# Kernel optimization log

Measured on AMD Instinct MI355X. Metric: run time of the kernel, lower is better.

## Reference

```python
"""One inference step of a hybrid decoder trunk (DEPTH layers), run for a prompt group and a sample group with the same weights.

Layer (pre-RMSNorm, plain residual adds):
  h = x + 1/2 * SwiGLU_1(rms(x))                              # macaron half-step FFN before mixing
  u = rms(h); one combined projection u @ w_in -> columns partitioned into
      GLA {q,k,v,r, low-rank alpha}, retention {q,k,v,g}, branch gates {gate_gla, gate_ret}
  GLA branch: h_t = diag(alpha_t) h_{t-1} + k_t^T v_t, o_t = q_t h_t, alpha = sigmoid(.)^(1/16)
  retention branch: S_t = gamma_h S_{t-1} + k_t^T v_t, o_t = q_t S_t, rotary on q/k, gamma_h = 1 - 2^(-5-h)
  both: per-head RMS group norm, swish output gate, chunkwise-recurrent evaluation (exact per-token causality)
  merge: mix = sigmoid(gate_gla) * (o_gla @ w_out[:V_A]) + sigmoid(gate_ret) * (o_ret @ w_out[V_A:])
  h = h + mix; h = h + 1/2 * SwiGLU_2(rms(h))                  # macaron half-step FFN after mixing
  h = h + (p_i @ w_ple_proj) * sigmoid(rms(h) @ w_ple_gate)    # per-layer input embedding
final RMSNorm.

Inputs:  x_prompt (BATCH, SEQ, D_MODEL), x_sample (DEC_BATCH, DEC_SEQ, D_MODEL),
         state_gla (DEPTH, DEC_BATCH, N_HEADS_A, DK_A, DV_A), state_ret (DEPTH, DEC_BATCH, N_HEADS_R, DK_R, DV_R),
         p_prompt (DEPTH, BATCH, SEQ, D_PLE), p_sample (DEPTH, DEC_BATCH, DEC_SEQ, D_PLE), weights.
Outputs: (y_prompt (BATCH, SEQ, D_MODEL), y_sample (DEC_BATCH, DEC_SEQ, D_MODEL),
          new_state_gla_prompt (DEPTH, BATCH, N_HEADS_A, DK_A, DV_A), new_state_ret_prompt (DEPTH, BATCH, N_HEADS_R, DK_R, DV_R),
          new_state_gla_sample (DEPTH, DEC_BATCH, N_HEADS_A, DK_A, DV_A), new_state_ret_sample (DEPTH, DEC_BATCH, N_HEADS_R, DK_R, DV_R))
"""
import jax, jax.numpy as jnp
from jax import lax
import numpy as np

D_MODEL = 1024
BATCH = 8
SEQ = 2048
DEPTH = 1
DEC_BATCH = 128
DEC_SEQ = 4
PAST_LEN = 16384

N_HEADS_A = 4
DK_A = D_MODEL // 16
DV_A = D_MODEL // 8
LOW_RANK = 16
GATE_TAU = 16.0
N_HEADS_R = 4
DK_R = D_MODEL // 16
DV_R = D_MODEL // 8
ROPE_BASE = 10000.0
QK_A = N_HEADS_A * DK_A
V_A = N_HEADS_A * DV_A
QK_R = N_HEADS_R * DK_R
V_R = N_HEADS_R * DV_R
D_FF = ((8 * D_MODEL // 3) + 127) // 128 * 128
D_PLE = 256
CHUNK = 64
EPS = 1e-6
IN_SPLITS = (QK_A, QK_A, V_A, V_A, QK_R, QK_R, V_R, V_R, LOW_RANK, D_MODEL, D_MODEL)
IN_COLS = sum(IN_SPLITS)


def _split_points():
    return [int(c) for c in np.cumsum(IN_SPLITS)[:-1]]


def _ret_log_decay():
    h = jnp.arange(N_HEADS_R, dtype=jnp.float32)
    return jnp.log1p(-jnp.exp2(-5.0 - h))


def rmsnorm(x, w):
    xf = x.astype(jnp.float32)
    y = xf * lax.rsqrt(jnp.mean(xf * xf, axis=-1, keepdims=True) + EPS)
    return (y * w).astype(x.dtype)


def group_rmsnorm(o, w, dtype):
    B, T, H, dv = o.shape
    y = o * lax.rsqrt(jnp.mean(o * o, axis=-1, keepdims=True) + EPS)
    return (y * w.reshape(H, dv)).reshape(B, T, H * dv).astype(dtype)


def swiglu(x, w_in, w_out):
    a, b = jnp.split(x @ w_in, 2, axis=-1)
    return (jax.nn.silu(a) * b) @ w_out


def rotary(x, pos):
    d = x.shape[-1]
    half = d // 2
    freq = ROPE_BASE ** (-jnp.arange(half, dtype=jnp.float32) / half)
    ang = pos.astype(jnp.float32)[:, None] * freq[None, :]
    cos = jnp.cos(ang)[None, :, None, :]
    sin = jnp.sin(ang)[None, :, None, :]
    x1 = x[..., :half].astype(jnp.float32)
    x2 = x[..., half:].astype(jnp.float32)
    return jnp.concatenate([x1 * cos - x2 * sin, x1 * sin + x2 * cos], axis=-1).astype(x.dtype)


def gated_linear_scan(q, k, v, log_decay, s0, chunk):
    """Chunkwise evaluation of h_t = diag(exp(g_t)) h_{t-1} + k_t^T v_t, o_t = q_t h_t.
    q, k: (B, T, H, dk); v: (B, T, H, dv); log_decay: (B, T, H, dk) or (B, T, H, 1); s0: (B, H, dk, dv).
    Returns o (B, T, H, dv) float32 and final state (B, H, dk, dv) float32."""
    B, T, H, dk = q.shape
    dv = v.shape[-1]
    dg = log_decay.shape[-1]
    n = T // chunk

    def to_chunks(a):
        return a.astype(jnp.float32).reshape(B, n, chunk, H, a.shape[-1]).transpose(1, 0, 3, 2, 4)

    causal = jnp.tril(jnp.ones((chunk, chunk), dtype=bool))[:, :, None]

    def step(s, inp):
        qc, kc, vc, gc = inp
        b = jnp.cumsum(gc, axis=2)
        b_last = b[:, :, -1:, :]
        diff = b[:, :, :, None, :] - b[:, :, None, :, :]
        decay = jnp.exp(jnp.where(causal, diff, -jnp.inf))
        if dg == 1:
            scores = jnp.einsum('bhid,bhjd->bhij', qc, kc) * decay[..., 0]
        else:
            scores = jnp.einsum('bhid,bhjd,bhijd->bhij', qc, kc, decay)
        o = jnp.einsum('bhij,bhjv->bhiv', scores, vc) + jnp.einsum('bhid,bhdv->bhiv', qc * jnp.exp(b), s)
        s_new = jnp.exp(b_last)[:, :, 0, :, None] * s + jnp.einsum('bhjd,bhjv->bhdv', kc * jnp.exp(b_last - b), vc)
        return s_new, o

    s_final, o = lax.scan(step, s0.astype(jnp.float32),
                          (to_chunks(q), to_chunks(k), to_chunks(v), to_chunks(log_decay)))
    o = o.transpose(1, 0, 3, 2, 4).reshape(B, T, H, dv)
    return o, s_final


def trunk_layer(x, p, s_gla0, s_ret0, pos,
                norm_ffn1, w_ffn1_in, w_ffn1_out, norm_mix, w_in, w_alpha_up, b_alpha,
                gn_gla, gn_ret, w_out, norm_ffn2, w_ffn2_in, w_ffn2_out,
                norm_ple, w_ple_gate, w_ple_proj):
    B, T, _ = x.shape
    chunk = CHUNK if T % CHUNK == 0 else T
    h = x + 0.5 * swiglu(rmsnorm(x, norm_ffn1), w_ffn1_in, w_ffn1_out)
    u = rmsnorm(h, norm_mix)
    qa, ka, va, ra, qr, kr, vr, gr, a_low, gate_a, gate_r = jnp.split(u @ w_in, _split_points(), axis=-1)
    qa = qa.reshape(B, T, N_HEADS_A, DK_A) * (DK_A ** -0.5)
    ka = ka.reshape(B, T, N_HEADS_A, DK_A)
    va = va.reshape(B, T, N_HEADS_A, DV_A)
    log_alpha = jax.nn.log_sigmoid((a_low @ w_alpha_up + b_alpha).astype(jnp.float32)) / GATE_TAU
    log_alpha = log_alpha.reshape(B, T, N_HEADS_A, DK_A)
    oa, s_gla = gated_linear_scan(qa, ka, va, log_alpha, s_gla0, chunk)
    oa = group_rmsnorm(oa, gn_gla, x.dtype) * jax.nn.silu(ra)
    qr = rotary(qr.reshape(B, T, N_HEADS_R, DK_R), pos)
    kr = rotary(kr.reshape(B, T, N_HEADS_R, DK_R), pos) * (DK_R ** -0.5)
    vr = vr.reshape(B, T, N_HEADS_R, DV_R)
    log_gamma = jnp.broadcast_to(_ret_log_decay()[None, None, :, None], (B, T, N_HEADS_R, 1))
    orr, s_ret = gated_linear_scan(qr, kr, vr, log_gamma, s_ret0, chunk)
    orr = group_rmsnorm(orr, gn_ret, x.dtype) * jax.nn.silu(gr)
    mix = jax.nn.sigmoid(gate_a) * (oa @ w_out[:V_A]) + jax.nn.sigmoid(gate_r) * (orr @ w_out[V_A:])
    h = h + mix
    h = h + 0.5 * swiglu(rmsnorm(h, norm_ffn2), w_ffn2_in, w_ffn2_out)
    h = h + (p @ w_ple_proj) * jax.nn.sigmoid(rmsnorm(h, norm_ple) @ w_ple_gate)
    return h, s_gla, s_ret


def setup_inputs(seed: int = 0) -> dict:
    key = jax.random.key(seed)
    ks = jax.random.split(key, 24)
    f32 = jnp.float32
    nrm = lambda k, shape, s: jax.random.normal(k, shape, f32) * s
    gain = lambda k, n: 1.0 + 0.02 * jax.random.normal(k, (DEPTH, n), f32)
    return {
        "x_prompt": nrm(ks[0], (BATCH, SEQ, D_MODEL), 1.0),
        "x_sample": nrm(ks[1], (DEC_BATCH, DEC_SEQ, D_MODEL), 1.0),
        "state_gla": nrm(ks[2], (DEPTH, DEC_BATCH, N_HEADS_A, DK_A, DV_A), 0.5),
        "state_ret": nrm(ks[3], (DEPTH, DEC_BATCH, N_HEADS_R, DK_R, DV_R), 0.5),
        "p_prompt": nrm(ks[4], (DEPTH, BATCH, SEQ, D_PLE), 1.0),
        "p_sample": nrm(ks[5], (DEPTH, DEC_BATCH, DEC_SEQ, D_PLE), 1.0),
        "norm_ffn1": gain(ks[6], D_MODEL),
        "w_ffn1_in": nrm(ks[7], (DEPTH, D_MODEL, 2 * D_FF), D_MODEL ** -0.5),
        "w_ffn1_out": nrm(ks[8], (DEPTH, D_FF, D_MODEL), D_FF ** -0.5),
        "norm_mix": gain(ks[9], D_MODEL),
        "w_in": nrm(ks[10], (DEPTH, D_MODEL, IN_COLS), D_MODEL ** -0.5),
        "w_alpha_up": nrm(ks[11], (DEPTH, LOW_RANK, QK_A), LOW_RANK ** -0.5),
        "b_alpha": nrm(ks[12], (DEPTH, QK_A), 0.01),
        "gn_gla": gain(ks[13], V_A),
        "gn_ret": gain(ks[14], V_R),
        "w_out": nrm(ks[15], (DEPTH, V_A + V_R, D_MODEL), (V_A + V_R) ** -0.5),
        "norm_ffn2": gain(ks[16], D_MODEL),
        "w_ffn2_in": nrm(ks[17], (DEPTH, D_MODEL, 2 * D_FF), D_MODEL ** -0.5),
        "w_ffn2_out": nrm(ks[18], (DEPTH, D_FF, D_MODEL), D_FF ** -0.5),
        "norm_ple": gain(ks[19], D_MODEL),
        "w_ple_gate": nrm(ks[20], (DEPTH, D_MODEL, D_MODEL), D_MODEL ** -0.5),
        "w_ple_proj": nrm(ks[21], (DEPTH, D_PLE, D_MODEL), D_PLE ** -0.5),
        "norm_final": 1.0 + 0.02 * jax.random.normal(ks[22], (D_MODEL,), f32),
    }


def reference(x_prompt, x_sample, state_gla, state_ret, p_prompt, p_sample,
              norm_ffn1, w_ffn1_in, w_ffn1_out, norm_mix, w_in, w_alpha_up, b_alpha,
              gn_gla, gn_ret, w_out, norm_ffn2, w_ffn2_in, w_ffn2_out,
              norm_ple, w_ple_gate, w_ple_proj, norm_final):
    Bp, Tp, _ = x_prompt.shape
    Bs, Ts, _ = x_sample.shape
    pos_prompt = jnp.arange(Tp, dtype=jnp.int32)
    pos_sample = PAST_LEN + jnp.arange(Ts, dtype=jnp.int32)
    hp, hs = x_prompt, x_sample
    gla_p, ret_p, gla_s, ret_s = [], [], [], []
    for i in range(DEPTH):
        w = (norm_ffn1[i], w_ffn1_in[i], w_ffn1_out[i], norm_mix[i], w_in[i], w_alpha_up[i], b_alpha[i],
             gn_gla[i], gn_ret[i], w_out[i], norm_ffn2[i], w_ffn2_in[i], w_ffn2_out[i],
             norm_ple[i], w_ple_gate[i], w_ple_proj[i])
        zero_gla = jnp.zeros((Bp, N_HEADS_A, DK_A, DV_A), jnp.float32)
        zero_ret = jnp.zeros((Bp, N_HEADS_R, DK_R, DV_R), jnp.float32)
        hp, sa_p, sr_p = trunk_layer(hp, p_prompt[i], zero_gla, zero_ret, pos_prompt, *w)
        hs, sa_s, sr_s = trunk_layer(hs, p_sample[i], state_gla[i], state_ret[i], pos_sample, *w)
        gla_p.append(sa_p.astype(state_gla.dtype))
        ret_p.append(sr_p.astype(state_ret.dtype))
        gla_s.append(sa_s.astype(state_gla.dtype))
        ret_s.append(sr_s.astype(state_ret.dtype))
    y_prompt = rmsnorm(hp, norm_final)
    y_sample = rmsnorm(hs, norm_final)
    return (y_prompt, y_sample, jnp.stack(gla_p), jnp.stack(ret_p), jnp.stack(gla_s), jnp.stack(ret_s))
```

## Files before the change

kernel.hip:

```cpp
#include <hip/hip_runtime.h>
#include <hip/hip_cooperative_groups.h>
#include <cstdio>
#include <cstdint>
namespace cg = cooperative_groups;
#ifndef MK_SINGLE
#define MK_SINGLE 1
#endif
constexpr int MP = 16384, MS = 512, MT = MP + MS, DM = 1024, FF = 2816, NQKV = 3328, DPLE = 256, WIN_N = 5136;
namespace pg8 {
#define PG8_LAS __attribute__((address_space(3)))
typedef unsigned short bf16_t;
typedef short bf16x8 __attribute__((ext_vector_type(8)));
typedef float f32x4 __attribute__((ext_vector_type(4)));
typedef unsigned u32x4 __attribute__((ext_vector_type(4)));
constexpr int BM = 256, BK = 64, HALF = 128, HTB = HALF * BK * 2  , STAGE_BYTES = 8 * HTB, NXCD = 8, WGM = 8;

__host__ __device__ __forceinline__ int lds_byte(int r, int c) { const int st = (r >> 4) * 2 + (c >> 5), rr = r & 15, cc = c & 31, ob = rr * 64 + cc * 2; return st * 1024 + (ob ^ (((ob >> 9) & 1) << 5)); }
__host__ __device__ __forceinline__ void stage_rc(int b, int& R, int& C) { const int st = b / 1024, sb = b % 1024, swz = sb ^ (((sb >> 9) & 1) << 5); R = (st >> 1) * 16 + swz / 64; C = (st & 1) * 32 + (swz % 64) / 2; }
__host__ __device__ __forceinline__ int perm32(int rho) { const int n = rho >> 4, i = rho & 15; return 8 * (i >> 2) + 4 * n + (i & 3); }

struct Unit { int pm, pn; };
struct Gemm { const bf16_t* A; const bf16_t* Bt; int M, N, K, lda, ldb; };

struct StaticOrder {
// ... 199 lines not shown
            PG8_LDA(At, 0, 1); PG8_STAGE(PG8_SA(0, 0), a2, voffA);
            PG8_BAR; PG8_WAIT_L(0); PG8_MMA(1, 0, At, B0); PG8_BAR; PG8_SCHED;
            PG8_STAGE(PG8_SB(0, 1), b2 + hstepB, voffB);
            PG8_WAIT_V(6); PG8_BAR; PG8_MMA(1, 1, At, B1); PG8_BAR;
            PG8_LDB(B0, 1, 0); PG8_SCHED; PG8_LDA(At, 1, 0); PG8_STAGE(PG8_SA(0, 1), a2 + hstepA, voffA);
            PG8_WAIT_L(8); PG8_BAR; PG8_WAIT_L(0); PG8_MMA(0, 0, At, B0); PG8_BAR; PG8_SCHED;
            PG8_LDB(B1, 1, 1); PG8_STAGE(PG8_SB(1, 0), b3, voffB);
            PG8_BAR; PG8_WAIT_L(0); PG8_MMA(0, 1, At, B1); PG8_BAR;
            PG8_LDA(At, 1, 1); PG8_STAGE(PG8_SA(1, 0), a3, voffA);
            PG8_BAR; PG8_WAIT_L(0); PG8_MMA(1, 0, At, B0); PG8_BAR; PG8_SCHED;
            PG8_STAGE(PG8_SB(1, 1), b3 + hstepB, voffB);
            PG8_WAIT_V(6); PG8_BAR; PG8_MMA(1, 1, At, B1); PG8_BAR;
            }
        }
        if constexpr (ALIGN_EPI) { if (wr == 0) PG8_BAR; }
        if constexpr (!Epi::AFTER_DRAIN) { E(acc, cur, wr, wc, fr, fq); S.done(cur); }
        if (!has_next) break;
#pragma unroll
        for (int a = 0; a < 2; ++a)
#pragma unroll
            for (int b = 0; b < 2; ++b)
#pragma unroll
                for (int m = 0; m < 4; ++m)
#pragma unroll
                    for (int n = 0; n < 2; ++n) acc[a][b][m][n] = (f32x4){0.f, 0.f, 0.f, 0.f};
        cur = nxt; cA = nA; cB = nB; ++ui;
        if constexpr (ALIGN_EPI) { if (wr == 1) PG8_BAR; }
    }
    PG8_WAIT_V(0);
    if constexpr (!ALIGN_EPI) { if (wr == 0) PG8_BAR; }
    PG8_BAR;
    if constexpr (Epi::AFTER_DRAIN) { E.fused(acc, cur, wr, wc, fr, fq, lds, wid, lane); S.done(cur); }
#undef PG8_SA
#undef PG8_SB
#undef PG8_STAGE
#undef PG8_LDA
#undef PG8_LDB
#undef PG8_MMA
#undef PG8_WAIT_V
#undef PG8_WAIT_L
#undef PG8_BAR
#undef PG8_SCHED
}
}

constexpr int NWAVES = 8;
constexpr size_t MiB = 1u << 20, HMiB = 1u << 19;
constexpr size_t WS_W1T = 1 * MiB, WS_W1OT = 12 * MiB, WS_WQKVT = 17 * MiB + HMiB, WS_WGAT = 24 * MiB, WS_WGRT = 26 * MiB, WS_WOT = 28 * MiB, WS_W2T = 30 * MiB, WS_W2OT = 41 * MiB,
                 WS_WPGT = 46 * MiB + HMiB, WS_WPPT = 48 * MiB + HMiB;
constexpr size_t WS_XN = 49 * MiB, WS_XN2 = 82 * MiB, WS_QK = 115 * MiB, WS_V = 148 * MiB, WS_RG = 181 * MiB, WS_AL = 214 * MiB, WS_G = 115 * MiB;
constexpr size_t WS_RP1 = 230 * MiB + HMiB, WS_RP2 = WS_RP1 + MiB + MiB / 4, WS_RP3 = WS_RP2 + MiB + MiB / 4, WS_COS = WS_RP3 + MiB + MiB / 4, WS_SIN = WS_COS + HMiB, WS_PBF = WS_SIN + HMiB, WS_END = WS_PBF + 9 * MiB;
static_assert(WS_END <= 256 * MiB, "d_ws map");
static_assert(WS_G + (size_t)MT * FF * 2 <= WS_AL, "G overlays QK|V|RG only");
constexpr size_t OUT_YS = (size_t)MP * DM, OUT_GP = OUT_YS + (size_t)MS * DM, OUT_RP = OUT_GP + 262144, OUT_GS = OUT_RP + 262144, OUT_RS = OUT_GS + 4194304;
constexpr int LDS_BYTES = 147456, RING_BYTES = 131072;

#define LAS __attribute__((address_space(3)))
typedef unsigned short bf16;
typedef unsigned v4u __attribute__((ext_vector_type(4)));
typedef float f32x4 __attribute__((ext_vector_type(4)));
typedef short bf16x8 __attribute__((ext_vector_type(8)));
#define LDS_WAIT() asm volatile("s_waitcnt lgkmcnt(0)" ::: "memory")
__device__ __forceinline__ unsigned f2bf(float f) { unsigned u = __builtin_bit_cast(unsigned, f); return (u + 0x7fffu + ((u >> 16) & 1u)) >> 16; }
__device__ __forceinline__ unsigned pk2(float lo, float hi) { return f2bf(lo) | (f2bf(hi) << 16); }
__device__ __forceinline__ float bf2f(unsigned short v) { return __uint_as_float((unsigned)v << 16); }
__device__ __forceinline__ float wave_sum(float v) {
#pragma unroll
    for (int o = 1; o < 64; o <<= 1) v += __shfl_xor(v, o);
    return v;
}
static __device__ const float ROPE_FREQ[32] = {1.000000000e+00f, 7.498942614e-01f, 5.623413324e-01f, 4.216965139e-01f, 3.162277639e-01f, 2.371373773e-01f, 1.778279394e-01f, 1.333521307e-01f, 1.000000015e-01f, 7.498941571e-02f, 5.623413250e-02f, 4.216965288e-02f, 3.162277490e-02f, 2.371373773e-02f, 1.778279431e-02f, 1.333521493e-02f, 9.999999776e-03f, 7.498941850e-03f, 5.623413250e-03f, 4.216964822e-03f, 3.162277630e-03f, 2.371373586e-03f, 1.778279431e-03f, 1.333521446e-03f, 1.000000047e-03f, 7.498942432e-04f, 5.623413017e-04f, 4.216965172e-04f, 3.162277571e-04f, 2.371373703e-04f, 1.778279402e-04f, 1.333521504e-04f};
__device__ __forceinline__ float ret_lg(int h) { return h == 0 ? -0.0317486983145803f : h == 1 ? -0.015748356968139168f : h == 2 ? -0.007843177461025893f : -0.003913899321136329f; }

struct Args { const float* in[23]; float* out; unsigned char* ws; int ph_lo, ph_hi; };

__device__ __forceinline__ void p0_item(const float* W, int N, int k0, int n0, bf16* WT, int K, int drow0, const float* sc, LAS float* scr, int lane) {
#pragma unroll 8
    for (int i = 0; i < 32; ++i) { const int kk = 2 * i + (lane >> 5); float v = W[(size_t)(k0 + kk) * N + n0 + (lane & 31)]; if (sc) v *= sc[k0 + kk]; scr[kk * 33 + (lane & 31)] = v; }
    LDS_WAIT(); asm volatile("" ::: "memory");
    const int c = lane & 7;
#pragma unroll
    for (int j = 0; j < 4; ++j) { const int n = (lane >> 3) + 8 * j; const LAS float* s = scr + (8 * c) * 33 + n;
        v4u o; o.x = pk2(s[0 * 33], s[1 * 33]); o.y = pk2(s[2 * 33], s[3 * 33]); o.z = pk2(s[4 * 33], s[5 * 33]); o.w = pk2(s[6 * 33], s[7 * 33]);
        *(v4u*)(WT + (size_t)(drow0 + n) * K + k0 + 8 * c) = o; }
    LDS_WAIT(); asm volatile("" ::: "memory");
}
__device__ __forceinline__ void p0_ffn_in(const float* W, bf16* WT, const float* sc, int r, LAS float* scr, int lane) {
    const int kb = r / 176, nb = r % 176, n0 = nb * 32, which = n0 / 2816, hid = n0 % 2816;
    p0_item(W, 5632, kb * 64, n0, WT, 1024, (hid / 128) * 256 + which * 128 + (hid % 128), sc, scr, lane);
}
__device__ __forceinline__ void p0_plain(const float* W, int K, int N, bf16* WT, const float* sc, int r, LAS float* scr, int lane) {
    const int nblk = N / 32, kb = r / nblk, nb = r % nblk;
    p0_item(W, N, kb * 64, nb * 32, WT, K, nb * 32, sc, scr, lane);
}
__device__ __forceinline__ void prologue(const Args& a, LAS unsigned char* lds, int vcu, int G, int tid) {
    const int lane = tid & 63, wave = __builtin_amdgcn_readfirstlane(tid >> 6);
    unsigned char* ws = a.ws;
    LAS float* scr = (LAS float*)(lds + wave * 16384);
    const int gw = vcu * NWAVES + wave, NGW = G * NWAVES;
    const float* w_in = a.in[10];
    constexpr int I_A = 2816, I_B = 1408, I_C = 1536, I_D = 512, I_F = 512, I_J = 128;
    constexpr int NITEMS = 2 * I_A + 2 * I_B + I_C + 2 * I_D + 2 * I_F + I_J;
    for (int it = gw; it < NITEMS; it += NGW) {
        int r = it;
        if (r < I_A) { p0_ffn_in(a.in[7], (bf16*)(ws + WS_W1T), nullptr, r, scr, lane); continue; } r -= I_A;
        if (r < I_A) { p0_ffn_in(a.in[17], (bf16*)(ws + WS_W2T), a.in[16], r, scr, lane); continue; } r -= I_A;
        if (r < I_B) { p0_plain(a.in[8], 2816, 1024, (bf16*)(ws + WS_W1OT), nullptr, r, scr, lane); continue; } r -= I_B;
        if (r < I_B) { p0_plain(a.in[18], 2816, 1024, (bf16*)(ws + WS_W2OT), nullptr, r, scr, lane); continue; } r -= I_B;
        if (r < I_C) { const int kb = r / 96, nb = r % 96, n0 = nb * 32; int d0 = n0;
            if (n0 >= 1536 && n0 < 2048) { const int base = n0 < 1792 ? 1536 : 1792, loc = n0 - base; d0 = base + ((loc & 63) >> 5) * 128 + (loc >> 6) * 32; }
            p0_item(w_in, WIN_N, kb * 64, n0, (bf16*)(ws + WS_WQKVT), 1024, d0, a.in[9], scr, lane); continue; } r -= I_C;
        if (r < I_D) { const int kb = r / 32, nb = r % 32; p0_item(w_in, WIN_N, kb * 64, 3088 + nb * 32, (bf16*)(ws + WS_WGAT), 1024, nb * 32, a.in[9], scr, lane); continue; } r -= I_D;
        if (r < I_D) { const int kb = r / 32, nb = r % 32; p0_item(w_in, WIN_N, kb * 64, 4112 + nb * 32, (bf16*)(ws + WS_WGRT), 1024, nb * 32, a.in[9], scr, lane); continue; } r -= I_D;
        if (r < I_F) { p0_plain(a.in[15], 1024, 1024, (bf16*)(ws + WS_WOT), nullptr, r, scr, lane); continue; } r -= I_F;
        if (r < I_F) { p0_plain(a.in[20], 1024, 1024, (bf16*)(ws + WS_WPGT), a.in[19], r, scr, lane); continue; } r -= I_F;
        p0_plain(a.in[21], 256, 1024, (bf16*)(ws + WS_WPPT), nullptr, r, scr, lane);
    }
    const int gt = vcu * (NWAVES * 64) + tid, NGT = G * NWAVES * 64;
    { const float* wau = a.in[11]; const float* nm = a.in[9]; bf16* WT = (bf16*)(ws + WS_WQKVT);
      for (int task = gt; task < 256 * 128; task += NGT) { const int j = task >> 7, k8 = (task & 127) * 8; float wj[16];
#pragma unroll
          for (int r = 0; r < 16; ++r) wj[r] = wau[r * 256 + j];
          float o[8];
#pragma unroll
          for (int kk = 0; kk < 8; ++kk) { const f32x4* p = (const f32x4*)(w_in + (size_t)(k8 + kk) * WIN_N + 3072); float s = 0.f;
#pragma unroll
              for (int q = 0; q < 4; ++q) { const f32x4 x = p[q]; s += x[0] * wj[4 * q] + x[1] * wj[4 * q + 1] + x[2] * wj[4 * q + 2] + x[3] * wj[4 * q + 3]; }
              o[kk] = s * nm[k8 + kk]; }
          v4u w; w.x = pk2(o[0], o[1]); w.y = pk2(o[2], o[3]); w.z = pk2(o[4], o[5]); w.w = pk2(o[6], o[7]);
          *(v4u*)(WT + (size_t)(3072 + j) * 1024 + k8) = w; } }
    { const f32x4* nw = (const f32x4*)a.in[6] + lane; bf16* XN = (bf16*)(ws + WS_XN);
      for (int m = gw; m < MT; m += NGW) { const float* xrow = m < MP ? a.in[0] + (size_t)m * DM : a.in[1] + (size_t)(m - MP) * DM;
          const f32x4* xr = (const f32x4*)xrow + lane; f32x4 v[4]; float s = 0.f;
#pragma unroll
          for (int j = 0; j < 4; ++j) { v[j] = xr[64 * j]; s += pg8::dot4(v[j]); }
          const float rs = rsqrtf(wave_sum(s) * (1.f / DM) + 1e-6f);
          unsigned long long* o8 = (unsigned long long*)(XN + (size_t)m * DM) + lane;
#pragma unroll
          for (int j = 0; j < 4; ++j) { const f32x4 g = nw[64 * j]; o8[64 * j] = (unsigned long long)pk2(v[j][0] * rs * g[0], v[j][1] * rs * g[1]) | ((unsigned long long)pk2(v[j][2] * rs * g[2], v[j][3] * rs * g[3]) << 32); } } }
    { bf16* PB = (bf16*)(ws + WS_PBF);
      for (int task = gt; task < MT * DPLE / 8; task += NGT) { const size_t e = (size_t)task * 8; const float* src = e < (size_t)MP * DPLE ? a.in[4] + e : a.in[5] + (e - (size_t)MP * DPLE);
          const f32x4 x0 = *(const f32x4*)src, x1 = *(const f32x4*)(src + 4); v4u w; w.x = pk2(x0[0], x0[1]); w.y = pk2(x0[2], x0[3]); w.z = pk2(x1[0], x1[1]); w.w = pk2(x1[2], x1[3]);
          *(v4u*)(PB + e) = w; } }
    { float* cT = (float*)(ws + WS_COS); float* sT = (float*)(ws + WS_SIN);
      for (int task = gt; task < 2052 * 32; task += NGT) { const int pi = task >> 5, d = task & 31, pos = pi < 2048 ? pi : 16384 + (pi - 2048);
          const float ang = (float)pos * ROPE_FREQ[d]; double t = (double)ang * 0.15915494309189535; t -= __builtin_rint(t); const float tf = (float)t;
          cT[task] = __builtin_amdgcn_cosf(tf); sT[task] = __builtin_amdgcn_sinf(tf); } }
}

constexpr int LQ = 72, LO = 136;
constexpr int S_Q = 0, S_K = 9216, S_KT = 18432, S_VT = 27648, S_P = 46080, S_ST = 55296, S_O = 73728, S_TOT = 91136, S_LAM = 93184, S_PART = 93440;
#define MFMA16(a, b, c) __builtin_amdgcn_mfma_f32_16x16x32_bf16(a, b, c, 0, 0, 0)
__device__ __forceinline__ void scan_prompt(LAS unsigned char* lds, int item, const Args& a, int tid) {
    const int b = item >> 3, hb = item & 7, br = hb >> 2, h = hb & 3;
    const int lane = tid & 63, w = __builtin_amdgcn_readfirstlane(tid >> 6), fr = lane & 15, fq = lane >> 4;
    unsigned char* ws = a.ws;
    const bf16* QK = (const bf16*)(ws + WS_QK); const bf16* V = (const bf16*)(ws + WS_V); bf16* RG = (bf16*)(ws + WS_RG); const float* AL = (const float*)(ws + WS_AL);
    LAS bf16* sQ = (LAS bf16*)(lds + S_Q); LAS bf16* sK = (LAS bf16*)(lds + S_K); LAS bf16* sKT = (LAS bf16*)(lds + S_KT); LAS bf16* sVT = (LAS bf16*)(lds + S_VT);
    LAS bf16* sP = (LAS bf16*)(lds + S_P); LAS bf16* sST = (LAS bf16*)(lds + S_ST); LAS bf16* sO = (LAS bf16*)(lds + S_O);
    LAS float* sTOT = (LAS float*)(lds + S_TOT); LAS float* sLAM = (LAS float*)(lds + S_LAM); LAS float* sPART = (LAS float*)(lds + S_PART);
    const float lg = ret_lg(h);
    const int qoff = br * 512 + h * 64, koff = qoff + 256, voff = br * 512 + h * 128;
    const float gnw = (br ? a.in[14] : a.in[13])[h * 128 + w * 16 + fr];
    f32x4 accS[4];
#pragma unroll
    for (int i = 0; i < 4; ++i) accS[i] = (f32x4){0.f, 0.f, 0.f, 0.f};
    for (int i = tid; i < 128 * LQ / 2; i += 512) ((LAS unsigned*)(lds + S_ST))[i] = 0u;
    unsigned short pq[8], pk[8]; float pg[8]; v4u pv[2], pr[2];
#define SCAN_PREFETCH(ch) do { const size_t row0_ = (size_t)b * 2048 + (size_t)(ch) * 64; \
        _Pragma("unroll") for (int i = 0; i < 8; ++i) { const size_t row = row0_ + w * 8 + i; pq[i] = QK[row * 1024 + qoff + lane]; pk[i] = QK[row * 1024 + koff + lane]; pg[i] = br ? lg : AL[row * 256 + h * 64 + lane]; } \
        _Pragma("unroll") for (int j = 0; j < 2; ++j) { const int p = tid + j * 512, t = p >> 4, c8 = (p & 15) * 8; pv[j] = *(const v4u*)(V + (row0_ + t) * 1024 + voff + c8); pr[j] = *(const v4u*)(RG + (row0_ + t) * 1024 + voff + c8); } } while (0)
    SCAN_PREFETCH(0);
    for (int ch = 0; ch < 32; ++ch) {
        const size_t row0 = (size_t)b * 2048 + (size_t)ch * 64;
        float bl[8], qf[8], kf[8]; float run = 0.f;
#pragma unroll
        for (int i = 0; i < 8; ++i) { run += pg[i]; bl[i] = run; qf[i] = bf2f(pq[i]); kf[i] = bf2f(pk[i]); }
        sTOT[w * 64 + lane] = run;
        __syncthreads();
        float off = 0.f, tot = 0.f;
#pragma unroll
        for (int s = 0; s < 8; ++s) { const float x = sTOT[s * 64 + lane]; tot += x; if (s < w) off += x; }
#pragma unroll
        for (int i = 0; i < 8; ++i) { const int t = w * 8 + i; const float bb = off + bl[i];
            sQ[t * LQ + lane] = (bf16)f2bf(qf[i] * __expf(bb)); sK[t * LQ + lane] = (bf16)f2bf(kf[i] * __expf(-bb)); sKT[lane * LQ + t] = (bf16)f2bf(kf[i] * __expf(tot - bb)); }
        if (w == 0) sLAM[lane] = __expf(tot);
#pragma unroll
        for (int j = 0; j < 2; ++j) { const int p = tid + j * 512, t = p >> 4, c8 = (p & 15) * 8; const v4u x = pv[j];
            sVT[(c8 + 0) * LQ + t] = (bf16)(x.x & 0xffffu); sVT[(c8 + 1) * LQ + t] = (bf16)(x.x >> 16); sVT[(c8 + 2) * LQ + t] = (bf16)(x.y & 0xffffu); sVT[(c8 + 3) * LQ + t] = (bf16)(x.y >> 16);
            sVT[(c8 + 4) * LQ + t] = (bf16)(x.z & 0xffffu); sVT[(c8 + 5) * LQ + t] = (bf16)(x.z >> 16); sVT[(c8 + 6) * LQ + t] = (bf16)(x.w & 0xffffu); sVT[(c8 + 7) * LQ + t] = (bf16)(x.w >> 16); }
        v4u rr[2]; rr[0] = pr[0]; rr[1] = pr[1];
        if (ch + 1 < 32) SCAN_PREFETCH(ch + 1);
        __syncthreads();
        { const int it = w >> 1;
#pragma unroll
          for (int jj = 0; jj < 2; ++jj) { const int jt = (w & 1) * 2 + jj; f32x4 p = (f32x4){0.f, 0.f, 0.f, 0.f};
              if (jt <= it) {
#pragma unroll
                  for (int ks = 0; ks < 2; ++ks) { const bf16x8 x = *(const LAS bf16x8*)(sQ + (it * 16 + fr) * LQ + ks * 32 + fq * 8), y = *(const LAS bf16x8*)(sK + (jt * 16 + fr) * LQ + ks * 32 + fq * 8); p = MFMA16(x, y, p); } }
#pragma unroll
              for (int r = 0; r < 4; ++r) { const int gi = it * 16 + 4 * fq + r, gj = jt * 16 + fr; sP[gi * LQ + gj] = (bf16)f2bf(gj <= gi ? p[r] : 0.f); } } }
#pragma unroll
        for (int dt = 0; dt < 4; ++dt) { const float lam = sLAM[dt * 16 + fr]; accS[dt] = accS[dt] * lam;
#pragma unroll
            for (int ks = 0; ks < 2; ++ks) { const bf16x8 x = *(const LAS bf16x8*)(sVT + (w * 16 + fr) * LQ + ks * 32 + fq * 8), y = *(const LAS bf16x8*)(sKT + (dt * 16 + fr) * LQ + ks * 32 + fq * 8); accS[dt] = MFMA16(x, y, accS[dt]); } }
        __syncthreads();
        f32x4 accO[4];
        { bf16x8 bv[2], bs[2];
#pragma unroll
          for (int ks = 0; ks < 2; ++ks) { bv[ks] = *(const LAS bf16x8*)(sVT + (w * 16 + fr) * LQ + ks * 32 + fq * 8); bs[ks] = *(const LAS bf16x8*)(sST + (w * 16 + fr) * LQ + ks * 32 + fq * 8); }
#pragma unroll
          for (int it = 0; it < 4; ++it) { f32x4 o = (f32x4){0.f, 0.f, 0.f, 0.f};
#pragma unroll
              for (int ks = 0; ks < 2; ++ks) { const bf16x8 x = *(const LAS bf16x8*)(sP + (it * 16 + fr) * LQ + ks * 32 + fq * 8); o = MFMA16(x, bv[ks], o); }
#pragma unroll
              for (int ks = 0; ks < 2; ++ks) { const bf16x8 x = *(const LAS bf16x8*)(sQ + (it * 16 + fr) * LQ + ks * 32 + fq * 8); o = MFMA16(x, bs[ks], o); }
              accO[it] = o;
#pragma unroll
              for (int r = 0; r < 4; ++r) { float s = o[r] * o[r]; s += __shfl_xor(s, 1); s += __shfl_xor(s, 2); s += __shfl_xor(s, 4); s += __shfl_xor(s, 8); if (fr == 0) sPART[(it * 16 + 4 * fq + r) * 8 + w] = s; } } }
        __syncthreads();
#pragma unroll
        for (int it = 0; it < 4; ++it)
#pragma unroll
            for (int r = 0; r < 4; ++r) { const int i = it * 16 + 4 * fq + r; const f32x4 p0 = *(const LAS f32x4*)(sPART + i * 8), p1 = *(const LAS f32x4*)(sPART + i * 8 + 4);
                const float ss = ((p0[0] + p0[1]) + (p0[2] + p0[3])) + ((p1[0] + p1[1]) + (p1[2] + p1[3])); const float rs = rsqrtf(ss * (1.0f / 128.0f) + 1e-6f);
                sO[i * LO + w * 16 + fr] = (bf16)f2bf(accO[it][r] * rs * gnw); }
#pragma unroll
        for (int dt = 0; dt < 4; ++dt)
#pragma unroll
            for (int r = 0; r < 4; ++r) sST[(w * 16 + 4 * fq + r) * LQ + dt * 16 + fr] = (bf16)f2bf(accS[dt][r]);
        __syncthreads();
#pragma unroll
        for (int j = 0; j < 2; ++j) { const int p = tid + j * 512, i = p >> 4, c8 = (p & 15) * 8; const v4u o8 = *(const LAS v4u*)(sO + i * LO + c8); const v4u g8 = rr[j]; v4u w8;
            w8.x = pk2(__uint_as_float(o8.x << 16) * __uint_as_float(g8.x << 16), __uint_as_float(o8.x & 0xffff0000u) * __uint_as_float(g8.x & 0xffff0000u));
            w8.y = pk2(__uint_as_float(o8.y << 16) * __uint_as_float(g8.y << 16), __uint_as_float(o8.y & 0xffff0000u) * __uint_as_float(g8.y & 0xffff0000u));
            w8.z = pk2(__uint_as_float(o8.z << 16) * __uint_as_float(g8.z << 16), __uint_as_float(o8.z & 0xffff0000u) * __uint_as_float(g8.z & 0xffff0000u));
            w8.w = pk2(__uint_as_float(o8.w << 16) * __uint_as_float(g8.w << 16), __uint_as_float(o8.w & 0xffff0000u) * __uint_as_float(g8.w & 0xffff0000u));
            *(v4u*)(RG + (row0 + i) * 1024 + voff + c8) = w8; }
    }
#undef SCAN_PREFETCH
    float* so = a.out + (br ? OUT_RP : OUT_GP) + (size_t)(b * 4 + h) * 8192;
#pragma unroll
    for (int dt = 0; dt < 4; ++dt)
#pragma unroll
        for (int r = 0; r < 4; ++r) so[(dt * 16 + fr) * 128 + w * 16 + 4 * fq + r] = accS[dt][r];
    __syncthreads();
}
__device__ __forceinline__ void scan_sample(LAS unsigned char* lds, int item, const Args& a, int tid) {
    const int bs = item >> 3, hb = item & 7, br = hb >> 2, h = hb & 3;
    const int lane = tid & 63, w = __builtin_amdgcn_readfirstlane(tid >> 6);
    unsigned char* ws = a.ws;
    const bf16* QK = (const bf16*)(ws + WS_QK); const bf16* Vb = (const bf16*)(ws + WS_V); bf16* RG = (bf16*)(ws + WS_RG); const float* AL = (const float*)(ws + WS_AL);
    LAS float* L = (LAS float*)lds;
    LAS float* sQ = L; LAS float* sK = L + 256; LAS float* sG = L + 512; LAS float* sV = L + 768; LAS float* sGT = L + 1280; LAS float* sQT = L + 1792; LAS float* sKH = L + 2048;
    LAS float* sLAM = L + 2304; LAS float* sPP = L + 2368; LAS float* sOP = L + 2384; LAS float* sSS = L + 4432;
    const size_t row0 = (size_t)MP + (size_t)bs * 4;
    const int qoff = br * 512 + h * 64, koff = qoff + 256, voff = br * 512 + h * 128;
    const float* S0 = (br ? a.in[3] : a.in[2]) + (size_t)(bs * 4 + h) * 8192;
    float* S1 = a.out + (br ? OUT_RS : OUT_GS) + (size_t)(bs * 4 + h) * 8192;
    const float* gn = (br ? a.in[14] : a.in[13]) + h * 128;
    const int c = tid & 127, dq = tid >> 7;
    float s0[16];
#pragma unroll
    for (int dd = 0; dd < 16; ++dd) s0[dd] = S0[(dq * 16 + dd) * 128 + c];
    if (tid < 256) { const int t = tid >> 6, d = tid & 63; const size_t row = row0 + t; sQ[t * 64 + d] = bf2f(QK[row * 1024 + qoff + d]); sK[t * 64 + d] = bf2f(QK[row * 1024 + koff + d]); sG[t * 64 + d] = br ? ret_lg(h) : AL[row * 256 + h * 64 + d]; }
    { const int t = tid >> 7; sV[t * 128 + c] = bf2f(Vb[(row0 + t) * 1024 + voff + c]); sGT[t * 128 + c] = bf2f(RG[(row0 + t) * 1024 + voff + c]); }
    const float gnc = gn[c];
    __syncthreads();
    if (tid < 64) { const int d = tid; float bc[4]; float run = 0.f;
#pragma unroll
        for (int t = 0; t < 4; ++t) { run += sG[t * 64 + d]; bc[t] = run; }
#pragma unroll
        for (int t = 0; t < 4; ++t) { sQT[t * 64 + d] = sQ[t * 64 + d] * __expf(bc[t]); sKH[t * 64 + d] = sK[t * 64 + d] * __expf(bc[3] - bc[t]); }
        sLAM[d] = __expf(bc[3]);
#pragma unroll
        for (int t = 0; t < 4; ++t)
#pragma unroll
            for (int j = 0; j < 4; ++j) if (j <= t) { float p = sQ[t * 64 + d] * sK[j * 64 + d] * __expf(bc[t] - bc[j]); p = wave_sum(p); if (d == 0) sPP[t * 4 + j] = p; } }
    __syncthreads();
    { float po[4] = {0.f, 0.f, 0.f, 0.f}; float vj[4];
#pragma unroll
      for (int j = 0; j < 4; ++j) vj[j] = sV[j * 128 + c];
#pragma unroll
      for (int dd = 0; dd < 16; ++dd) { const int d = dq * 16 + dd; const float s = s0[dd];
#pragma unroll
          for (int t = 0; t < 4; ++t) po[t] += sQT[t * 64 + d] * s;
          float sn = sLAM[d] * s;
#pragma unroll
          for (int j = 0; j < 4; ++j) sn += sKH[j * 64 + d] * vj[j];
          S1[d * 128 + c] = sn; }
#pragma unroll
      for (int t = 0; t < 4; ++t) sOP[(dq * 4 + t) * 128 + c] = po[t]; }
    __syncthreads();
    { const int t = tid >> 7; float o = (sOP[(0 * 4 + t) * 128 + c] + sOP[(1 * 4 + t) * 128 + c]) + (sOP[(2 * 4 + t) * 128 + c] + sOP[(3 * 4 + t) * 128 + c]);
#pragma unroll
      for (int j = 0; j < 4; ++j) if (j <= t) o += sPP[t * 4 + j] * sV[j * 128 + c];
      const float ss = wave_sum(o * o); if (lane == 0) sSS[w] = ss;
      __syncthreads();
      const float rs = rsqrtf((sSS[2 * t] + sSS[2 * t + 1]) * (1.0f / 128.0f) + 1e-6f);
      RG[(row0 + t) * 1024 + voff + c] = (bf16)f2bf(o * rs * gnc * sGT[t * 128 + c]); }
    __syncthreads();
}

__global__ void __launch_bounds__(NWAVES * 64, 2) mk_fwd(Args args) {
    extern __shared__ __attribute__((aligned(16))) unsigned char lds_raw[];
    LAS unsigned char* lds = (LAS unsigned char*)lds_raw;
    const int tid = threadIdx.x, lane = tid & 63, wave = __builtin_amdgcn_readfirstlane(tid >> 6);
    const int G = gridDim.x, bx = blockIdx.x, vcu = (G % 8 == 0) ? (bx % 8) * (G / 8) + bx / 8 : bx;
    unsigned char* ws = args.ws;
    const int lo = args.ph_lo, hi = args.ph_hi;
#define IN(k) (lo <= (k) && (k) < hi)
#if MK_SINGLE
#define SEAM(k) do { if (IN(k) && IN((k) + 1)) cg::this_grid().sync(); } while (0)
#else
#define SEAM(k) do { } while (0)
#endif
    bf16* XN = (bf16*)(ws + WS_XN); bf16* XN2 = (bf16*)(ws + WS_XN2); bf16* GB = (bf16*)(ws + WS_G);
    bf16* QK = (bf16*)(ws + WS_QK); bf16* VB = (bf16*)(ws + WS_V); bf16* RG = (bf16*)(ws + WS_RG); float* AL = (float*)(ws + WS_AL);
    float* RP1 = (float*)(ws + WS_RP1); float* RP2 = (float*)(ws + WS_RP2); float* RP3 = (float*)(ws + WS_RP3);
    float* H = args.out;

    if (IN(0)) { prologue(args, lds, vcu, G, tid); } SEAM(0);
    if (IN(1)) {
        pg8::Gemm g{XN, (const bf16*)(ws + WS_W1T), MT, 2 * FF, DM, DM, DM}; pg8::StaticOrder S; S.init(MT, 2 * FF, G, bx);
        pg8::EpiSwiGLU E{GB, nullptr};
        pg8::gemm_phase<pg8::EpiSwiGLU, pg8::StaticOrder, true, true>(lds, g, S, E);
    } SEAM(1);
    if (IN(2)) {
        pg8::Gemm g{GB, (const bf16*)(ws + WS_W1OT), MT, DM, FF, FF, FF}; pg8::StaticOrder S; S.init(MT, DM, G, bx);
        pg8::EpiResid E{args.in[0], args.in[1], H, XN, RP1};
        pg8::gemm_phase<pg8::EpiResid, pg8::StaticOrder, true, true>(lds, g, S, E);
    } SEAM(2);
    if (IN(3)) {
        pg8::Gemm g{XN, (const bf16*)(ws + WS_WQKVT), MT, NQKV, DM, DM, DM}; pg8::StaticOrder S; S.init(MT, NQKV, G, bx);
        pg8::EpiQKV E{QK, VB, RG, AL, RP1, args.in[12], (const float*)(ws + WS_COS), (const float*)(ws + WS_SIN)};
        pg8::gemm_phase<pg8::EpiQKV, pg8::StaticOrder, true, true>(lds, g, S, E);
    } SEAM(3);
    if (IN(4)) {
        if (G >= 128) { if (bx < 64) scan_prompt(lds, bx, args, tid); else for (int it = bx - 64; it < 1024; it += G - 64) scan_sample(lds, it, args, tid); }
        else { for (int it = bx; it < 64; it += G) scan_prompt(lds, it, args, tid); for (int it = bx; it < 1024; it += G) scan_sample(lds, it, args, tid); }
    } SEAM(4);
    if (IN(5)) {
        pg8::StaticOrder S; S.init(MT, DM, G, bx);
        { pg8::Gemm g{XN, (const bf16*)(ws + WS_WGAT), MT, DM, DM, DM, DM}; pg8::EpiSig E{QK, RP1}; pg8::gemm_phase<pg8::EpiSig, pg8::StaticOrder, true, true>(lds, g, S, E); }
        { pg8::Gemm g{XN, (const bf16*)(ws + WS_WGRT), MT, DM, DM, DM, DM}; pg8::EpiSig E{VB, RP1}; pg8::gemm_phase<pg8::EpiSig, pg8::StaticOrder, true, true>(lds, g, S, E); }
        { pg8::Gemm g{RG, (const bf16*)(ws + WS_WOT), MT, DM, 512, DM, DM}; pg8::EpiGateAcc E{QK, H, nullptr, nullptr}; pg8::gemm_phase<pg8::EpiGateAcc, pg8::StaticOrder, true, true>(lds, g, S, E); }
        { pg8::Gemm g{RG + 512, (const bf16*)(ws + WS_WOT) + 512, MT, DM, 512, DM, DM}; pg8::EpiGateAcc E{VB, H, XN2, RP2}; pg8::gemm_phase<pg8::EpiGateAcc, pg8::StaticOrder, true, true>(lds, g, S, E); }
    } SEAM(5);
    if (IN(6)) {
        pg8::Gemm g{XN2, (const bf16*)(ws + WS_W2T), MT, 2 * FF, DM, DM, DM}; pg8::StaticOrder S; S.init(MT, 2 * FF, G, bx);
        pg8::EpiSwiGLU E{GB, RP2};
        pg8::gemm_phase<pg8::EpiSwiGLU, pg8::StaticOrder, true, true>(lds, g, S, E);
    } SEAM(6);
    if (IN(7)) {
        pg8::Gemm g{GB, (const bf16*)(ws + WS_W2OT), MT, DM, FF, FF, FF}; pg8::StaticOrder S; S.init(MT, DM, G, bx);
        pg8::EpiResid E{H, H + (size_t)MP * DM, H, XN, RP3};
        pg8::gemm_phase<pg8::EpiResid, pg8::StaticOrder, true, true>(lds, g, S, E);
    } SEAM(7);
    if (IN(8)) {
        pg8::StaticOrder S; S.init(MT, DM, G, bx);
        { pg8::Gemm g{XN, (const bf16*)(ws + WS_WPGT), MT, DM, DM, DM, DM}; pg8::EpiSig E{QK, RP3}; pg8::gemm_phase<pg8::EpiSig, pg8::StaticOrder, true, true>(lds, g, S, E); }
        { pg8::Gemm g{(const bf16*)(ws + WS_PBF), (const bf16*)(ws + WS_WPPT), MT, DM, DPLE, DPLE, DPLE}; pg8::EpiGateAcc E{QK, H, nullptr, nullptr}; pg8::gemm_phase<pg8::EpiGateAcc, pg8::StaticOrder, true, true>(lds, g, S, E); }
    } SEAM(8);
    if (IN(9)) {
        const f32x4* nw = (const f32x4*)args.in[22] + lane; const int gw = vcu * NWAVES + wave, NGW = G * NWAVES;
        for (int m = gw; m < MT; m += NGW) { f32x4* xr = (f32x4*)(H + (size_t)m * DM) + lane; f32x4 v[4]; float s = 0.f;
#pragma unroll
            for (int j = 0; j < 4; ++j) { v[j] = xr[64 * j]; s += pg8::dot4(v[j]); }
            const float rs = rsqrtf(wave_sum(s) * (1.f / DM) + 1e-6f);
#pragma unroll
            for (int j = 0; j < 4; ++j) xr[64 * j] = v[j] * rs * nw[64 * j]; }
    }
#undef IN
#undef SEAM
}

extern "C" void kernel_launch(void* const* d_in, const int* in_sizes, int n_in, void* d_out, int out_size, void* d_ws, size_t ws_size, hipStream_t stream) {
    static int grid = 0;
    if (grid == 0) {
        if (n_in != 23 || ws_size < WS_END) { fprintf(stderr, "kernel_launch: unexpected inputs (n_in %d, ws %zu)\n", n_in, ws_size); grid = -1; return; }
        int dev = 0, cus = 0, per_cu = 0;
        if (hipGetDevice(&dev) != hipSuccess || hipDeviceGetAttribute(&cus, hipDeviceAttributeMultiprocessorCount, dev) != hipSuccess) { grid = -1; return; }
        if (hipFuncSetAttribute((const void*)mk_fwd, hipFuncAttributeMaxDynamicSharedMemorySize, LDS_BYTES) != hipSuccess) { fprintf(stderr, "kernel_launch: hipFuncSetAttribute failed\n"); grid = -1; return; }
        if (hipOccupancyMaxActiveBlocksPerMultiprocessor(&per_cu, (const void*)mk_fwd, NWAVES * 64, LDS_BYTES) != hipSuccess || per_cu < 1) { per_cu = 1; (void)hipGetLastError(); }
        grid = cus * 1;
    }
    if (grid < 0) return;
    Args a{};
    for (int i = 0; i < 23; ++i) a.in[i] = (const float*)d_in[i];
    a.out = (float*)d_out; a.ws = (unsigned char*)d_ws;
#if MK_SINGLE
    a.ph_lo = 0; a.ph_hi = 10;
    void* kargs[] = {&a};
    hipError_t e = hipLaunchCooperativeKernel((const void*)mk_fwd, dim3(grid), dim3(NWAVES * 64), kargs, LDS_BYTES, stream);
    if (e != hipSuccess) fprintf(stderr, "kernel_launch: cooperative launch failed: %s (grid %d)\n", hipGetErrorString(e), grid);
#else
    for (int p = 0; p < 10; ++p) { a.ph_lo = p; a.ph_hi = p + 1; hipLaunchKernelGGL(mk_fwd, dim3(grid), dim3(NWAVES * 64), LDS_BYTES, stream, a); }
#endif
}
```

Before: 1.776 ms.

## Replace cooperative grid sync with hierarchical per-XCD atomic barrier

Swaps cg::this_grid().sync() at phase seams for a custom two-level barrier. Blocks first arrive on a per-XCD counter, and the last arriver of each XCD then joins a top-level counter across XCDs, which is meant to cut cross-die atomic traffic and barrier latency. Each launch now needs an extra hipMemsetAsync to zero the barrier words in the workspace. It also relies on the XCC_ID hardware register, spin timeouts, and the memset not clobbering workspace data that is still in use.

```diff
diff --git a/kernel.hip b/kernel.hip
--- a/kernel.hip
+++ b/kernel.hip
@@ -525,6 +525,74 @@
     __syncthreads();
 }
 
+#define XB_TMO      128
+#define XB_XCNT(j)  (256  + 64 * (j))
+#define XB_XSUB(j)  (1280 + 64 * (j))
+#define XB_XGEN(j)  (2304 + 64 * (j))
+#define XB_TOP      3328
+#define XB_TOPGEN   3392
+#define XCD_BAR_WORDS 3456
+#define XB_SPIN_CAP (1u << 18)
+
+__device__ __forceinline__ unsigned xb_ld(unsigned* p)              { return __hip_atomic_load(p, __ATOMIC_RELAXED, __HIP_MEMORY_SCOPE_AGENT); }
+__device__ __forceinline__ unsigned xb_add(unsigned* p, unsigned v) { return __hip_atomic_fetch_add(p, v, __ATOMIC_RELAXED, __HIP_MEMORY_SCOPE_AGENT); }
+__device__ __forceinline__ unsigned xb_xcc_id() { return (unsigned)__builtin_amdgcn_s_getreg((3 << 11) | 20) & 0xFu; }
+#define XB_SPIN(cond, bar) do { unsigned _sp = 0; while (cond) { __builtin_amdgcn_s_sleep(1); \
+    if ((++_sp & 255u) == 0u) { if (xb_ld(&(bar)[XB_TMO])) break; if (_sp > XB_SPIN_CAP) { atomicAdd(&(bar)[XB_TMO], 1u); break; } } } } while (0)
+
+struct XcdBarrier {
+    unsigned* bar; unsigned x;
+    volatile LAS unsigned* st;
+};
+
+__device__ __forceinline__ XcdBarrier xcd_barrier_post(unsigned* bar, volatile LAS unsigned* st) {
+    XcdBarrier b; b.bar = bar; b.x = xb_xcc_id(); b.st = st;
+    if (threadIdx.x == 0) (void)xb_add(&bar[XB_XCNT(b.x)], 1u);
+    return b;
+}
+__device__ __forceinline__ void xcd_barrier_complete(unsigned* bar, unsigned x, unsigned& nloc, unsigned& nx) {
+    const unsigned G = gridDim.x * gridDim.y * gridDim.z;
+    unsigned sum, cnt, mine, sp = 0u;
+    for (;;) {
+        sum = 0u; cnt = 0u; mine = 0u;
+#pragma unroll
+        for (unsigned j = 0; j < 16; ++j) { const unsigned c = xb_ld(&bar[XB_XCNT(j)]); sum += c; cnt += (c > 0u) ? 1u : 0u; mine = (j == x) ? c : mine; }
+        if (sum == G) break;
+        __builtin_amdgcn_s_sleep(1);
+        if ((++sp & 255u) == 0u) { if (xb_ld(&bar[XB_TMO])) break; if (sp > XB_SPIN_CAP) { atomicAdd(&bar[XB_TMO], 1u); break; } }
+    }
+    nloc = mine > 0u ? mine : 1u; nx = cnt > 0u ? cnt : 1u;
+}
+
+__device__ __forceinline__ void xcd_barrier(const XcdBarrier& b) {
+    asm volatile("s_waitcnt vmcnt(0)" ::: "memory");
+    __syncthreads();
+    if (threadIdx.x == 0) {
+        unsigned* bar = b.bar;
+        __builtin_amdgcn_s_waitcnt(0);
+        unsigned nloc = b.st[0], nx = b.st[1];
+        if (nloc == 0u) { xcd_barrier_complete(bar, b.x, nloc, nx); b.st[0] = nloc; b.st[1] = nx; }
+        const unsigned old = xb_add(&bar[XB_XSUB(b.x)], 1u);
+        const unsigned gen = old / nloc;
+        if (old + 1u == (gen + 1u) * nloc) {
+            __builtin_amdgcn_fence(__ATOMIC_RELEASE, "agent");
+            asm volatile("s_waitcnt vmcnt(0)" ::: "memory");
+            const unsigned og = xb_add(&bar[XB_TOP], 1u);
+            const unsigned tg = og / nx;
+            if (og + 1u == (tg + 1u) * nx) xb_add(&bar[XB_TOPGEN], 1u);
+            else XB_SPIN(xb_ld(&bar[XB_TOPGEN]) == tg, bar);
+            __builtin_amdgcn_fence(__ATOMIC_ACQUIRE, "agent");
+            xb_add(&bar[XB_XGEN(b.x)], 1u);
+            asm volatile("s_waitcnt vmcnt(0)" ::: "memory");
+        } else {
+            XB_SPIN(xb_ld(&bar[XB_XGEN(b.x)]) == gen, bar);
+            __builtin_amdgcn_fence(__ATOMIC_ACQUIRE, "agent");
+            asm volatile("s_waitcnt vmcnt(0)" ::: "memory");
+        }
+    }
+    __syncthreads();
+}
+
 __global__ void __launch_bounds__(NWAVES * 64, 2) mk_fwd(Args args) {
     extern __shared__ __attribute__((aligned(16))) unsigned char lds_raw[];
     LAS unsigned char* lds = (LAS unsigned char*)lds_raw;
@@ -534,7 +602,12 @@
     const int lo = args.ph_lo, hi = args.ph_hi;
 #define IN(k) (lo <= (k) && (k) < hi)
 #if MK_SINGLE
-#define SEAM(k) do { if (IN(k) && IN((k) + 1)) cg::this_grid().sync(); } while (0)
+    volatile LAS unsigned* MISC = (volatile LAS unsigned*)(lds + RING_BYTES + 320);
+    if (tid < 64) ((LAS unsigned*)(lds + RING_BYTES))[tid + 64] = 0u;
+    __syncthreads();
+    XcdBarrier bar = xcd_barrier_post((unsigned*)ws + 4096, MISC + 8);
+    if (hi > 1000) cg::this_grid().sync();
+#define SEAM(k) do { if (IN(k) && IN((k) + 1)) xcd_barrier(bar); } while (0)
 #else
 #define SEAM(k) do { } while (0)
 #endif
@@ -613,6 +686,7 @@
     for (int i = 0; i < 23; ++i) a.in[i] = (const float*)d_in[i];
     a.out = (float*)d_out; a.ws = (unsigned char*)d_ws;
 #if MK_SINGLE
+    if (hipMemsetAsync(d_ws, 0, 65536, stream) != hipSuccess) { fprintf(stderr, "kernel_launch: hipMemsetAsync failed\n"); return; }
     a.ph_lo = 0; a.ph_hi = 10;
     void* kargs[] = {&a};
     hipError_t e = hipLaunchCooperativeKernel((const void*)mk_fwd, dim3(grid), dim3(NWAVES * 64), kargs, LDS_BYTES, stream);
```

Measured after the change: 1.564 ms. 11.9% less time.
